# Kernel tuning notes

Hardware: AMD Instinct MI355X
Metric: run time of the kernel (lower is better)

## Reference

```python
"""Two-layer interleaved hybrid streaming-encoder trunk.

Layer i uses token mixer (i mod 2): layer 0 = stick-breaking attention, layer 1 =
Griffin RG-LRU recurrent block. Each layer is a Conformer-style macaron block:
  x = x + 1/2 * SwiGLU(RMSNorm(x))
  x = x + Mixer(RMSNorm(x))
  x = x + 1/2 * SwiGLU(RMSNorm(x))
All mixers are causal: stick-breaking reads only strictly earlier frames, and
the RG-LRU uses a left-padded depthwise conv plus a forward recurrence.

Input  x: (BATCH, SEQ, D_MODEL) float32
Output  : (BATCH, SEQ, D_MODEL)
"""
import math
import jax, jax.numpy as jnp
from jax import lax

D_MODEL = 1024
BATCH = 8
SEQ = 2048
DEPTH = 2

N_MIXERS = 2
SB_HEADS = 16
SB_HEAD_DIM = D_MODEL // SB_HEADS
Q_BLOCK = 128
LRU_WIDTH = D_MODEL
LRU_BLOCKS = 16
LRU_BLOCK_W = LRU_WIDTH // LRU_BLOCKS
LRU_C = 8.0
CONV_W = 4
D_FF = 2816
NORM_EPS = 1e-6


def rms_norm(x, gain):
    xf = x.astype(jnp.float32)
    y = xf * lax.rsqrt(jnp.mean(xf * xf, axis=-1, keepdims=True) + NORM_EPS)
    return (y * gain.astype(jnp.float32)).astype(x.dtype)


def swiglu(xn, w_in, w_out):
    gate, up = jnp.split(xn @ w_in, 2, axis=-1)
    return (jax.nn.silu(gate) * up) @ w_out


def stick_breaking_attention(xn, w_qkv, q_gain, k_gain, w_o):
    """A[t,s] = beta[t,s] * prod_{s<j<t} (1 - beta[t,j]), beta = sigmoid(q.k/sqrt(d)), s < t."""
    b, s, _ = xn.shape
    qkv = (xn @ w_qkv).reshape(b, s, 3, SB_HEADS, SB_HEAD_DIM)
    q = rms_norm(qkv[:, :, 0], q_gain).astype(jnp.float32).transpose(0, 2, 1, 3)
    k = rms_norm(qkv[:, :, 1], k_gain).astype(jnp.float32).transpose(0, 2, 1, 3)
    v = qkv[:, :, 2].astype(jnp.float32).transpose(0, 2, 1, 3)
    scale = 1.0 / math.sqrt(SB_HEAD_DIM)
    outs = []
    for blk in range(s // Q_BLOCK):
        lo = blk * Q_BLOCK
        hi = lo + Q_BLOCK
        z = jnp.einsum('bhqd,bhkd->bhqk', q[:, :, lo:hi], k[:, :, :hi]) * scale
        t_idx = lo + jnp.arange(Q_BLOCK)[:, None]
        s_idx = jnp.arange(hi)[None, :]
        mask = s_idx < t_idx
        log_beta = jax.nn.log_sigmoid(z)
        log_1m = jnp.where(mask, jax.nn.log_sigmoid(-z), 0.0)
        rev = lax.cumsum(log_1m, axis=3, reverse=True)
        rev_excl = jnp.concatenate([rev[..., 1:], jnp.zeros_like(rev[..., :1])], axis=-1)
        w = jnp.where(mask, jnp.exp(log_beta + rev_excl), 0.0)
        outs.append(jnp.einsum('bhqk,bhkd->bhqd', w, v[:, :, :hi]))
    o = jnp.concatenate(outs, axis=2)
    o = o.transpose(0, 2, 1, 3).reshape(b, s, SB_HEADS * SB_HEAD_DIM).astype(xn.dtype)
    return o @ w_o


def rglru_block(xn, w_in, conv_w, conv_b, w_r, b_r, w_i, b_i, lam, w_o):
    """Griffin recurrent block: GeLU gate branch * RG-LRU(conv(x branch))."""
    b, s, _ = xn.shape
    xb, yb = jnp.split(xn @ w_in, 2, axis=-1)
    y = jax.nn.gelu(yb, approximate=True)
    xpad = jnp.pad(xb, ((0, 0), (CONV_W - 1, 0), (0, 0)))
    xc = conv_b + sum(conv_w[j] * xpad[:, j:j + s] for j in range(CONV_W))
    xh = xc.reshape(b, s, LRU_BLOCKS, LRU_BLOCK_W)
    r = jax.nn.sigmoid(jnp.einsum('bsnc,ncd->bsnd', xh, w_r).reshape(b, s, LRU_WIDTH) + b_r)
    i = jax.nn.sigmoid(jnp.einsum('bsnc,ncd->bsnd', xh, w_i).reshape(b, s, LRU_WIDTH) + b_i)
    log_a = LRU_C * r.astype(jnp.float32) * jax.nn.log_sigmoid(lam.astype(jnp.float32))
    a = jnp.exp(log_a)
    mult = jnp.sqrt(-jnp.expm1(2.0 * log_a))
    u = mult * (i * xc).astype(jnp.float32)

    def combine(left, right):
        a_l, h_l = left
        a_r, h_r = right
        return a_l * a_r, a_r * h_l + h_r

    _, h = lax.associative_scan(combine, (a, u), axis=1)
    return (h.astype(xn.dtype) * y) @ w_o


def setup_inputs(seed: int = 0) -> dict:
    key = jax.random.key(seed)
    keys = iter(jax.random.split(key, 40))

    def normal(shape, scale):
        return jax.random.normal(next(keys), shape, jnp.float32) * scale

    def gain(n):
        return 1.0 + normal((n,), 0.02)

    def lam_init(n):
        a_c = jax.random.uniform(next(keys), (n,), jnp.float32, 0.9, 0.999)
        a = a_c ** (1.0 / LRU_C)
        return jnp.log(a) - jnp.log1p(-a)

    d, f, w = D_MODEL, D_FF, LRU_WIDTH
    p = {}
    p["x"] = normal((BATCH, SEQ, d), 1.0)
    p["l0_ff1_norm"] = gain(d)
    p["l0_ff1_w_in"] = normal((d, 2 * f), d ** -0.5)
    p["l0_ff1_w_out"] = normal((f, d), f ** -0.5)
    p["l0_mix_norm"] = gain(d)
    p["l0_sb_w_qkv"] = normal((d, 3 * SB_HEADS * SB_HEAD_DIM), d ** -0.5)
    p["l0_sb_q_norm"] = gain(SB_HEAD_DIM)
    p["l0_sb_k_norm"] = gain(SB_HEAD_DIM)
    p["l0_sb_w_o"] = normal((SB_HEADS * SB_HEAD_DIM, d), d ** -0.5)
    p["l0_ff2_norm"] = gain(d)
    p["l0_ff2_w_in"] = normal((d, 2 * f), d ** -0.5)
    p["l0_ff2_w_out"] = normal((f, d), f ** -0.5)
    p["l1_ff1_norm"] = gain(d)
    p["l1_ff1_w_in"] = normal((d, 2 * f), d ** -0.5)
    p["l1_ff1_w_out"] = normal((f, d), f ** -0.5)
    p["l1_mix_norm"] = gain(d)
    p["l1_lru_w_in"] = normal((d, 2 * w), d ** -0.5)
    p["l1_lru_conv_w"] = normal((CONV_W, w), CONV_W ** -0.5)
    p["l1_lru_conv_b"] = normal((w,), 0.01)
    p["l1_lru_w_r"] = normal((LRU_BLOCKS, LRU_BLOCK_W, LRU_BLOCK_W), LRU_BLOCK_W ** -0.5)
    p["l1_lru_b_r"] = normal((w,), 0.01)
    p["l1_lru_w_i"] = normal((LRU_BLOCKS, LRU_BLOCK_W, LRU_BLOCK_W), LRU_BLOCK_W ** -0.5)
    p["l1_lru_b_i"] = normal((w,), 0.01)
    p["l1_lru_lambda"] = lam_init(w)
    p["l1_lru_w_o"] = normal((w, d), w ** -0.5)
    p["l1_ff2_norm"] = gain(d)
    p["l1_ff2_w_in"] = normal((d, 2 * f), d ** -0.5)
    p["l1_ff2_w_out"] = normal((f, d), f ** -0.5)
    return p


def reference(x,
              l0_ff1_norm, l0_ff1_w_in, l0_ff1_w_out,
              l0_mix_norm, l0_sb_w_qkv, l0_sb_q_norm, l0_sb_k_norm, l0_sb_w_o,
              l0_ff2_norm, l0_ff2_w_in, l0_ff2_w_out,
              l1_ff1_norm, l1_ff1_w_in, l1_ff1_w_out,
              l1_mix_norm, l1_lru_w_in, l1_lru_conv_w, l1_lru_conv_b,
              l1_lru_w_r, l1_lru_b_r, l1_lru_w_i, l1_lru_b_i, l1_lru_lambda, l1_lru_w_o,
              l1_ff2_norm, l1_ff2_w_in, l1_ff2_w_out):
    ffn1 = [(l0_ff1_norm, l0_ff1_w_in, l0_ff1_w_out),
            (l1_ff1_norm, l1_ff1_w_in, l1_ff1_w_out)]
    ffn2 = [(l0_ff2_norm, l0_ff2_w_in, l0_ff2_w_out),
            (l1_ff2_norm, l1_ff2_w_in, l1_ff2_w_out)]
    mixers = [(l0_mix_norm, (l0_sb_w_qkv, l0_sb_q_norm, l0_sb_k_norm, l0_sb_w_o)),
              (l1_mix_norm, (l1_lru_w_in, l1_lru_conv_w, l1_lru_conv_b, l1_lru_w_r, l1_lru_b_r,
                             l1_lru_w_i, l1_lru_b_i, l1_lru_lambda, l1_lru_w_o))]
    for layer in range(DEPTH):
        n1, wi1, wo1 = ffn1[layer]
        x = x + 0.5 * swiglu(rms_norm(x, n1), wi1, wo1)
        mix_norm, mix_params = mixers[layer]
        xn = rms_norm(x, mix_norm)
        if layer % N_MIXERS == 0:
            x = x + stick_breaking_attention(xn, *mix_params)
        else:
            x = x + rglru_block(xn, *mix_params)
        n2, wi2, wo2 = ffn2[layer]
        x = x + 0.5 * swiglu(rms_norm(x, n2), wi2, wo2)
    return x
```

## Files before the change

kernel.hip:

```cpp
#include <hip/hip_runtime.h>
#include <hip/hip_cooperative_groups.h>
#include <cstdio>
#include <cstdint>
namespace cg = cooperative_groups;
__device__ __forceinline__ int lane_id_() { int l; asm volatile("v_mbcnt_lo_u32_b32 %0, -1, 0\n\tv_mbcnt_hi_u32_b32 %0, -1, %0" : "=v"(l)); return l; }
namespace pg8 {
#define PG8_LAS __attribute__((address_space(3)))
typedef unsigned short bf16_t;
typedef short bf16x8 __attribute__((ext_vector_type(8)));
typedef float f32x4 __attribute__((ext_vector_type(4)));
typedef unsigned u32x4 __attribute__((ext_vector_type(4)));
constexpr int BM = 256, BK = 64, HALF = 128, HTB = HALF * BK * 2  , STAGE_BYTES = 8 * HTB, NXCD = 8, WGM = 8;

__host__ __device__ __forceinline__ int lds_byte(int r, int c) { const int st = (r >> 4) * 2 + (c >> 5), rr = r & 15, cc = c & 31, ob = rr * 64 + cc * 2; return st * 1024 + (ob ^ (((ob >> 9) & 1) << 5)); }
__host__ __device__ __forceinline__ void stage_rc(int b, int& R, int& C) { const int st = b / 1024, sb = b % 1024, swz = sb ^ (((sb >> 9) & 1) << 5); R = (st >> 1) * 16 + swz / 64; C = (st & 1) * 32 + (swz % 64) / 2; }
__host__ __device__ __forceinline__ int perm32(int rho) { const int n = rho >> 4, i = rho & 15; return 8 * (i >> 2) + 4 * n + (i & 3); }

struct Unit { int pm, pn; };
struct Gemm { const bf16_t* A; const bf16_t* Bt; int M, N, K; };

struct StaticOrder {
    int nM, nN, nwg, G, c;
    __host__ __device__ void init(int M, int N, int G_, int c_) { nM = M / BM; nN = N / BM; nwg = nM * nN; G = G_; c = c_; }
    __host__ __device__ bool next(int i, Unit& u) const {
// ... 264 lines not shown
#pragma unroll
    for (int i = 0; i < 8; ++i) { LAS float* d = scr + (r0 + 8 * i) * 33 + 4 * c4; d[0] = v[i][0] * gv[i]; d[1] = v[i][1] * gv[i]; d[2] = v[i][2] * gv[i]; d[3] = v[i][3] * gv[i]; }
    asm volatile("s_waitcnt lgkmcnt(0)" ::: "memory");
    const int c = lane & 7;
#pragma unroll
    for (int j = 0; j < 4; ++j) { const int n = (lane >> 3) + 8 * j; const LAS float* s = scr + (8 * c) * 33 + n;
        v4u o; o.x = pk_bf16(s[0 * 33], s[1 * 33]); o.y = pk_bf16(s[2 * 33], s[3 * 33]); o.z = pk_bf16(s[4 * 33], s[5 * 33]); o.w = pk_bf16(s[6 * 33], s[7 * 33]);
        *(v4u*)(WT + (size_t)(drow0 + n) * K + k0 + 8 * c) = o; }
    asm volatile("s_waitcnt lgkmcnt(0)" ::: "memory");
}
template <bool SWIGLU> __device__ __forceinline__ void transpose_item(const float* W, const float* gain, int K, int N, bf16* WT, LAS float* scr, int item, int lane) {
    const int nblk = N / 32, kb = item / nblk, nb = item % nblk, n0 = 32 * nb;
    int drow0 = n0;
    if (SWIGLU) { const int up = n0 >= FF, f = up ? n0 - FF : n0; drow0 = 256 * (f >> 7) + (up ? 128 : 0) + (f & 127); }
    transpose_tile(W, gain, K, N, 64 * kb, n0, WT, drow0, scr, lane);
}

__device__ __forceinline__ void cvt_phase(const float* x, bf16* xn, float* ssq, int gw, int ngw, int lane) {
    for (int m = gw; m < M; m += ngw) {
        const f32x4* xr = (const f32x4*)(x + (size_t)m * D) + lane;
        f32x4 v[4]; float s = 0.f;
#pragma unroll
        for (int j = 0; j < 4; ++j) { v[j] = xr[64 * j]; s += (v[j].x * v[j].x + v[j].y * v[j].y) + (v[j].z * v[j].z + v[j].w * v[j].w); }
        s = wave_sum(s);
        if (lane == 0) ssq[m] = s;
        v2u* o = (v2u*)(xn + (size_t)m * D) + lane;
#pragma unroll
        for (int j = 0; j < 4; ++j) { v2u w; w.x = pk_bf16(v[j].x, v[j].y); w.y = pk_bf16(v[j].z, v[j].w); o[64 * j] = w; }
    }
}

constexpr int KP = 72;
constexpr float SB_EXIT = 40.0f * 1.44269504089f;
typedef short v4i16_t __attribute__((ext_vector_type(4)));
__device__ __forceinline__ v2u vtr(const LAS bf16* p) { return __builtin_bit_cast(v2u, __builtin_amdgcn_ds_read_tr16_b64_v4i16((LAS v4i16_t*)p)); }
__device__ __forceinline__ void attn_phase(LAS unsigned char* lds, const bf16* Q, const bf16* K, const bf16* V, bf16* O, const float* qg, const float* kg, int gw, int ngw, int wave_s) {
    int tid_ = wave_s * 64 + lane_id_(); asm volatile("" : "+v"(tid_));
    const int lane = tid_ & 63, w = __builtin_amdgcn_readfirstlane(tid_ >> 6), hi = lane >> 5, ql = lane & 31;
    LAS bf16* Ks = (LAS bf16*)(lds + w * (64 * KP * 2));
    LAS bf16* Vs = Ks + 32 * KP;
    const int skey = lane >> 3, sch = lane & 7;
    const LAS bf16* vtb = Vs + (4 * hi + ((lane & 15) >> 2)) * KP + 16 * ((lane >> 4) & 1) + 4 * (lane & 3);
    for (int wu = gw; wu < BATCH * NH * 64; wu += ngw) {
        const int qblk = wu & 63, bh = wu >> 6, b = bh >> 4, h = bh & 15;
        const int tq = 32 * qblk + ql;
        bf16x8 qf[4];
        {
            const bf16* qp = Q + (size_t)(b * SEQ + tq) * D + h * HD + 8 * hi;
            float qv[4][8]; float ss = 0.f;
#pragma unroll
            for (int s = 0; s < 4; ++s) { const v4u r = *(const v4u*)(qp + 16 * s);
                qv[s][0] = bf_lo(r.x); qv[s][1] = bf_hi(r.x); qv[s][2] = bf_lo(r.y); qv[s][3] = bf_hi(r.y); qv[s][4] = bf_lo(r.z); qv[s][5] = bf_hi(r.z); qv[s][6] = bf_lo(r.w); qv[s][7] = bf_hi(r.w);
#pragma unroll
                for (int j = 0; j < 8; ++j) ss += qv[s][j] * qv[s][j]; }
            ss += __shfl_xor(ss, 32);
            const float rs = (0.125f * LOG2E) * __builtin_amdgcn_rsqf(ss * (1.f / HD) + EPS);
#pragma unroll
            for (int s = 0; s < 4; ++s) { float gp[8];
#pragma unroll
                for (int j = 0; j < 8; ++j) gp[j] = qg[16 * s + 8 * hi + j] * kg[16 * s + 8 * hi + j];
                v4u p;
                p.x = pk_bf16(qv[s][0] * rs * gp[0], qv[s][1] * rs * gp[1]); p.y = pk_bf16(qv[s][2] * rs * gp[2], qv[s][3] * rs * gp[3]);
                p.z = pk_bf16(qv[s][4] * rs * gp[4], qv[s][5] * rs * gp[5]); p.w = pk_bf16(qv[s][6] * rs * gp[6], qv[s][7] * rs * gp[7]);
                qf[s] = __builtin_bit_cast(bf16x8, p); }
        }
        f32x16 o0, o1;
#pragma unroll
        for (int i = 0; i < 16; ++i) { o0[i] = 0.f; o1[i] = 0.f; }
        float R = 0.f;
        v4u krA[4], vrA[4], krB[4], vrB[4];
        int kb = qblk;
        const bf16* kbase = K + (size_t)(b * SEQ + skey) * D + h * HD + 8 * sch;
        const bf16* vbase = V + (size_t)(b * SEQ + skey) * D + h * HD + 8 * sch;
#define ATT_LOAD(KR, VR, KBL) do { _Pragma("unroll") for (int i = 0; i < 4; ++i) { KR[i] = *(const v4u*)(kbase + (size_t)(32 * (KBL) + 8 * i) * D); VR[i] = *(const v4u*)(vbase + (size_t)(32 * (KBL) + 8 * i) * D); } } while (0)
#define ATT_BLOCK(KR, VR, KBC) do { \
            _Pragma("unroll") for (int i = 0; i < 4; ++i) { \
                float kf[8] = {bf_lo(KR[i].x), bf_hi(KR[i].x), bf_lo(KR[i].y), bf_hi(KR[i].y), bf_lo(KR[i].z), bf_hi(KR[i].z), bf_lo(KR[i].w), bf_hi(KR[i].w)}; \
                float ss = 0.f; \
                _Pragma("unroll") for (int j = 0; j < 8; ++j) ss += kf[j] * kf[j]; \
                ss += __uint_as_float(__builtin_amdgcn_mov_dpp(__float_as_uint(ss), 0xB1, 0xF, 0xF, true)); ss += __uint_as_float(__builtin_amdgcn_mov_dpp(__float_as_uint(ss), 0x4E, 0xF, 0xF, true)); ss += __uint_as_float(__builtin_amdgcn_mov_dpp(__float_as_uint(ss), 0x141, 0xF, 0xF, true)); \
                const float rs = __builtin_amdgcn_rsqf(ss * (1.f / HD) + EPS); \
                v4u p_; p_.x = pk_bf16(kf[0] * rs, kf[1] * rs); p_.y = pk_bf16(kf[2] * rs, kf[3] * rs); \
                p_.z = pk_bf16(kf[4] * rs, kf[5] * rs); p_.w = pk_bf16(kf[6] * rs, kf[7] * rs); \
                *(LAS v4u*)(Ks + (skey + 8 * i) * KP + 8 * sch) = p_; \
                *(LAS v4u*)(Vs + (skey + 8 * i) * KP + 8 * sch) = VR[i]; \
            } \
            if ((KBC) >= 2) ATT_LOAD(KR, VR, (KBC) - 2); \
            f32x16 p; \
            _Pragma("unroll") for (int i = 0; i < 16; ++i) p[i] = 0.f; \
            _Pragma("unroll") for (int s = 0; s < 4; ++s) { const bf16x8 kf = *(const LAS bf16x8*)(Ks + ql * KP + 16 * s + 8 * hi); \
                p = __builtin_amdgcn_mfma_f32_32x32x16_bf16(kf, qf[s], p, 0, 0, 0); } \
            const bool diag = ((KBC) == qblk); \
            { \
                float sp[16], lb[16]; \
                _Pragma("unroll") for (int i = 0; i < 16; ++i) { \
                    const float z = p[i]; \
                    const float e = __builtin_amdgcn_exp2f(-fabsf(z)); \
                    const float l = __builtin_amdgcn_logf(1.0f + e); \
                    const int kl = 8 * (i >> 2) + 4 * hi + (i & 3); \
                    const bool valid = !diag || (kl < ql); \
                    sp[i] = valid ? fmaxf(z, 0.f) + l : 0.f; \
                    lb[i] = valid ? fminf(z, 0.f) - l : -1e30f; \
                } \
                float run = R; \
                _Pragma("unroll") for (int g = 3; g >= 0; --g) { \
                    const float Gm = (sp[4 * g] + sp[4 * g + 1]) + (sp[4 * g + 2] + sp[4 * g + 3]); \
                    const float Go = __shfl_xor(Gm, 32); \
                    const float aft = hi ? run : run + Go; \
                    const float e3 = aft, e2 = e3 + sp[4 * g + 3], e1 = e2 + sp[4 * g + 2], e0 = e1 + sp[4 * g + 1]; \
                    p[4 * g + 3] = __builtin_amdgcn_exp2f(lb[4 * g + 3] - e3); \
                    p[4 * g + 2] = __builtin_amdgcn_exp2f(lb[4 * g + 2] - e2); \
                    p[4 * g + 1] = __builtin_amdgcn_exp2f(lb[4 * g + 1] - e1); \
                    p[4 * g + 0] = __builtin_amdgcn_exp2f(lb[4 * g + 0] - e0); \
                    run += Gm + Go; \
                } \
                R = run; \
            } \
            _Pragma("unroll") for (int s2 = 0; s2 < 2; ++s2) { \
                v4u pa; pa.x = pk_bf16(p[8 * s2 + 0], p[8 * s2 + 1]); pa.y = pk_bf16(p[8 * s2 + 2], p[8 * s2 + 3]); \
                pa.z = pk_bf16(p[8 * s2 + 4], p[8 * s2 + 5]); pa.w = pk_bf16(p[8 * s2 + 6], p[8 * s2 + 7]); \
                const bf16x8 pav = __builtin_bit_cast(bf16x8, pa); \
                const LAS bf16* vp = vtb + (16 * s2) * KP; \
                v4u vb; { const v2u a_ = vtr(vp), c_ = vtr(vp + 8 * KP); vb.x = a_.x; vb.y = a_.y; vb.z = c_.x; vb.w = c_.y; } \
                o0 = __builtin_amdgcn_mfma_f32_32x32x16_bf16(pav, __builtin_bit_cast(bf16x8, vb), o0, 0, 0, 0); \
                { const v2u a_ = vtr(vp + 32), c_ = vtr(vp + 8 * KP + 32); vb.x = a_.x; vb.y = a_.y; vb.z = c_.x; vb.w = c_.y; } \
                o1 = __builtin_amdgcn_mfma_f32_32x32x16_bf16(pav, __builtin_bit_cast(bf16x8, vb), o1, 0, 0, 0); \
            } \
            done = ((KBC) == 0) || (__builtin_amdgcn_ballot_w64(R < SB_EXIT) == 0ull); \
        } while (0)
        ATT_LOAD(krA, vrA, kb);
        if (kb >= 1) ATT_LOAD(krB, vrB, kb - 1);
        for (;;) {
            bool done;
            ATT_BLOCK(krA, vrA, kb);
            if (done) break;
            ATT_BLOCK(krB, vrB, kb - 1);
            if (done) break;
            kb -= 2;
        }
#undef ATT_LOAD
#undef ATT_BLOCK
        {
            LAS bf16* Ot = Ks;
#pragma unroll
            for (int i = 0; i < 16; ++i) { const int r = 8 * (i >> 2) + 4 * hi + (i & 3);
                Ot[r * KP + ql] = (bf16)(pk_bf16(o0[i], 0.f) & 0xffffu); Ot[r * KP + 32 + ql] = (bf16)(pk_bf16(o1[i], 0.f) & 0xffffu); }
            bf16* op = O + (size_t)(b * SEQ + 32 * qblk + skey) * D + h * HD + 8 * sch;
#pragma unroll
            for (int i = 0; i < 4; ++i) *(v4u*)(op + (size_t)(8 * i) * D) = *(const LAS v4u*)(Ot + (skey + 8 * i) * KP + 8 * sch);
        }
    }
}

constexpr int LT = 128, NCH = SEQ / LT;
#define LDS_BARRIER() do { asm volatile("s_waitcnt lgkmcnt(0)" ::: "memory"); __builtin_amdgcn_s_barrier(); asm volatile("" ::: "memory"); } while (0)
__device__ __forceinline__ void lru_phase(LAS unsigned char* lds, const bf16* XB, const bf16* Y, bf16* HY, const bf16* WRt, const bf16* WIt,
        const float* convw, const float* convb, const float* br, const float* bi, const float* lam, unsigned long long* gran, int G, int bid, int wave_s) {
    int tid = wave_s * 64 + lane_id_(); asm volatile("" : "+v"(tid));
    const int lane = tid & 63, w = __builtin_amdgcn_readfirstlane(tid >> 6), hi = lane >> 5, ql = lane & 31;
    LAS float* xcF = (LAS float*)lds;
    LAS bf16* wL = (LAS bf16*)(lds + 32768);
    LAS bf16* xcB = (LAS bf16*)(lds + 65536);
    LAS float* segA = (LAS float*)(lds + 65536 + 128 * KP * 2);
    LAS float* segH = segA + 512;
    LAS float* pA = segH + 512;
    LAS float* pH = pA + 1024;
    LAS bf16* yL = (LAS bf16*)(lds + 65536 + 128 * KP * 2 + 16384);
    const int st = tid >> 3, cc = 8 * (tid & 7);
    LAS float* parL = (LAS float*)(lds + 118784);
    int n_loaded = -1;
    const int rb = w >> 1, cbk = w & 1, d = 32 * cbk + ql;
    v4u xt[2][4], yv[2];
#define LRU_LOAD_X(u_) do { const int ch_ = (u_) >> 7, bn_ = (u_) & 127, b_ = bn_ >> 4, n_ = bn_ & 15, t0_ = ch_ * LT, c0_ = 64 * n_; \
        _Pragma("unroll") for (int r = 0; r < 2; ++r) { yv[r] = *(const v4u*)(Y + (size_t)(b_ * SEQ + t0_ + st + 64 * r) * D + c0_ + cc); \
            _Pragma("unroll") for (int j = 0; j < 4; ++j) { const int ts = t0_ + st + 64 * r + j - 3; xt[r][j] = ts >= 0 ? *(const v4u*)(XB + (size_t)(b_ * SEQ + ts) * D + c0_ + cc) : (v4u){0u, 0u, 0u, 0u}; } } } while (0)
    if (bid < BATCH * 16 * NCH) LRU_LOAD_X(bid);
    for (int unit = bid; unit < BATCH * 16 * NCH; unit += G) {
        const int ch = unit >> 7, bn = unit & 127, b = bn >> 4, n = bn & 15;
        const int t0 = ch * LT, c0 = 64 * n;
        if (n != n_loaded) {
            LDS_BARRIER();
            if (tid < 256) parL[tid] = convw[(tid >> 6) * D + c0 + (tid & 63)];
            else if (tid < 320) parL[tid] = convb[c0 + tid - 256];
            else if (tid < 384) parL[tid] = br[c0 + tid - 320];
            else if (tid < 448) parL[tid] = bi[c0 + tid - 384];
            else { const float lm = lam[c0 + tid - 448]; parL[tid] = -8.0f * (fmaxf(-lm, 0.f) + __builtin_amdgcn_logf(1.0f + __builtin_amdgcn_exp2f(-fabsf(lm) * LOG2E)) * LN2); }
#pragma unroll
            for (int r = 0; r < 2; ++r) { const int e = tid + 512 * r, gate = e >> 9, row = (e >> 3) & 63, chk = e & 7;
                *(LAS v4u*)(wL + (gate * 64 + row) * KP + 8 * chk) = *(const v4u*)((gate ? WIt : WRt) + (size_t)n * 4096 + row * 64 + 8 * chk); }
            n_loaded = n;
        }
        LDS_BARRIER();
        {
            float cw[4][8], cb[8];
#pragma unroll
            for (int j = 0; j < 4; ++j) { const f32x4 c0v = *(const LAS f32x4*)(parL + j * 64 + cc), c1v = *(const LAS f32x4*)(parL + j * 64 + cc + 4);
                cw[j][0] = c0v[0]; cw[j][1] = c0v[1]; cw[j][2] = c0v[2]; cw[j][3] = c0v[3]; cw[j][4] = c1v[0]; cw[j][5] = c1v[1]; cw[j][6] = c1v[2]; cw[j][7] = c1v[3]; }
            { const f32x4 c0v = *(const LAS f32x4*)(parL + 256 + cc), c1v = *(const LAS f32x4*)(parL + 256 + cc + 4);
                cb[0] = c0v[0]; cb[1] = c0v[1]; cb[2] = c0v[2]; cb[3] = c0v[3]; cb[4] = c1v[0]; cb[5] = c1v[1]; cb[6] = c1v[2]; cb[7] = c1v[3]; }
#pragma unroll
            for (int r = 0; r < 2; ++r) {
                const int t = st + 64 * r;
                float acc[8];
#pragma unroll
                for (int e = 0; e < 8; ++e) acc[e] = cb[e];
#pragma unroll
                for (int j = 0; j < 4; ++j) {
                    const v4u x = xt[r][j];
                    acc[0] += cw[j][0] * bf_lo(x.x); acc[1] += cw[j][1] * bf_hi(x.x); acc[2] += cw[j][2] * bf_lo(x.y); acc[3] += cw[j][3] * bf_hi(x.y);
                    acc[4] += cw[j][4] * bf_lo(x.z); acc[5] += cw[j][5] * bf_hi(x.z); acc[6] += cw[j][6] * bf_lo(x.w); acc[7] += cw[j][7] * bf_hi(x.w);
                }
                *(LAS f32x4*)(xcF + t * 64 + cc) = (f32x4){acc[0], acc[1], acc[2], acc[3]}; *(LAS f32x4*)(xcF + t * 64 + cc + 4) = (f32x4){acc[4], acc[5], acc[6], acc[7]};
                v4u p; p.x = pk_bf16(acc[0], acc[1]); p.y = pk_bf16(acc[2], acc[3]); p.z = pk_bf16(acc[4], acc[5]); p.w = pk_bf16(acc[6], acc[7]);
                *(LAS v4u*)(xcB + t * KP + cc) = p;
                *(LAS v4u*)(yL + t * KP + cc) = yv[r];
            }
        }
        if (unit + G < BATCH * 16 * NCH) LRU_LOAD_X(unit + G);
        LDS_BARRIER();
        unsigned xa[2] = {0u, 0u}, xh[2] = {0u, 0u}, xt_[2] = {0u, 0u};
#pragma unroll
        for (int q = 0; q < 2; ++q) { const int kk = w + 8 * q;
            if (kk < ch) { const unsigned long long* g = gran + ((size_t)(b * NCH + kk) * D + c0 + lane) * 2;
                const unsigned long long ya = __hip_atomic_load(g, __ATOMIC_RELAXED, __HIP_MEMORY_SCOPE_AGENT), yh = __hip_atomic_load(g + 1, __ATOMIC_RELAXED, __HIP_MEMORY_SCOPE_AGENT);
                xa[q] = (unsigned)ya; xh[q] = (unsigned)yh; xt_[q] = (unsigned)(ya >> 32) & (unsigned)(yh >> 32); } }
        float av[16], uv[16];
        const int c = lane, sg = 2 * rb + hi, tb = 32 * rb + 16 * hi;
        {
            f32x16 pr, pi;
#pragma unroll
            for (int i = 0; i < 16; ++i) { pr[i] = 0.f; pi[i] = 0.f; }
            const int trow = 32 * rb + 16 * ((ql >> 2) & 1) + 4 * (ql >> 3) + (ql & 3);
#pragma unroll
            for (int s = 0; s < 4; ++s) {
                const bf16x8 af = *(const LAS bf16x8*)(xcB + trow * KP + 16 * s + 8 * hi);
                const bf16x8 wr_ = *(const LAS bf16x8*)(wL + d * KP + 16 * s + 8 * hi), wi_ = *(const LAS bf16x8*)(wL + (64 + d) * KP + 16 * s + 8 * hi);
                pr = __builtin_amdgcn_mfma_f32_32x32x16_bf16(af, wr_, pr, 0, 0, 0);
                pi = __builtin_amdgcn_mfma_f32_32x32x16_bf16(af, wi_, pi, 0, 0, 0);
            }
            const float brv = parL[320 + d], biv = parL[384 + d], ls8 = parL[448 + d];
            float A = 1.f, H = 0.f;
#pragma unroll
            for (int i = 0; i < 16; ++i) {
                const float r = pg8::fast_sigmoid(pr[i] + brv), ig = pg8::fast_sigmoid(pi[i] + biv);
                const float la = ls8 * r;
                const float a = __builtin_amdgcn_exp2f(la * LOG2E);
                const float mult = __builtin_amdgcn_sqrtf(fmaxf(1.0f - a * a, 0.f));
                const float u = mult * ig * xcF[(tb + i) * 64 + d];
                av[i] = a; uv[i] = u; H = a * H + u; A *= a;
            }
            segA[sg * 64 + d] = A; segH[sg * 64 + d] = H;
        }
        LDS_BARRIER();
        if (w == 0 && ch < NCH - 1) {
            float At = 1.f, Ht = 0.f;
#pragma unroll
            for (int s = 0; s < 8; ++s) { const float a = segA[s * 64 + c], hh = segH[s * 64 + c]; Ht = a * Ht + hh; At *= a; }
            unsigned long long* g = gran + ((size_t)(b * NCH + ch) * D + c0 + c) * 2;
            __hip_atomic_store(g, (1ull << 32) | (unsigned long long)__float_as_uint(At), __ATOMIC_RELAXED, __HIP_MEMORY_SCOPE_AGENT);
            __hip_atomic_store(g + 1, (1ull << 32) | (unsigned long long)__float_as_uint(Ht), __ATOMIC_RELAXED, __HIP_MEMORY_SCOPE_AGENT);
        }
#pragma unroll
        for (int q = 0; q < 2; ++q) { const int kk = w + 8 * q;
            if (kk < ch) {
                const unsigned long long* g = gran + ((size_t)(b * NCH + kk) * D + c0 + c) * 2;
                for (unsigned spins = 0; spins < (1u << 22); ++spins) {
                    if (__all(xt_[q] == 1u)) break;
                    __builtin_amdgcn_s_sleep(1);
                    const unsigned long long ya = __hip_atomic_load(g, __ATOMIC_RELAXED, __HIP_MEMORY_SCOPE_AGENT), yh = __hip_atomic_load(g + 1, __ATOMIC_RELAXED, __HIP_MEMORY_SCOPE_AGENT);
                    xa[q] = (unsigned)ya; xh[q] = (unsigned)yh; xt_[q] = (unsigned)(ya >> 32) & (unsigned)(yh >> 32); }
                pA[kk * 64 + c] = __uint_as_float(xa[q]); pH[kk * 64 + c] = __uint_as_float(xh[q]);
            } }
        LDS_BARRIER();
        {
            float h = 0.f;
            for (int kk = 0; kk < ch; ++kk) h = pA[kk * 64 + d] * h + pH[kk * 64 + d];
            for (int s = 0; s < 7; ++s) { if (s < sg) h = segA[s * 64 + d] * h + segH[s * 64 + d]; }
#pragma unroll
            for (int i = 0; i < 16; ++i) { const int t = tb + i; h = av[i] * h + uv[i];
                const float yv_ = __uint_as_float((unsigned)yL[t * KP + d] << 16);
                xcB[t * KP + d] = (bf16)(pk_bf16(h * yv_, 0.f) & 0xffffu); }
        }
        LDS_BARRIER();
#pragma unroll
        for (int r = 0; r < 2; ++r) *(v4u*)(HY + (size_t)(b * SEQ + t0 + st + 64 * r) * D + c0 + cc) = *(const LAS v4u*)(xcB + (st + 64 * r) * KP + cc);
    }
}

#define RLX_AGENT __ATOMIC_RELAXED, __HIP_MEMORY_SCOPE_AGENT
#define XB_TMO      128
#define XB_XCNT(j)  (256  + 64 * (j))
#define XB_XSUB(j)  (1280 + 64 * (j))
#define XB_XGEN(j)  (2304 + 64 * (j))
#define XB_TOP      3328
#define XB_TOPGEN   3392
#define XCD_BAR_WORDS 3456
#define XB_SPIN_CAP (1u << 18)

__device__ __forceinline__ unsigned xb_ld(unsigned* p)              { return __hip_atomic_load(p, __ATOMIC_RELAXED, __HIP_MEMORY_SCOPE_AGENT); }
__device__ __forceinline__ unsigned xb_add(unsigned* p, unsigned v) { return __hip_atomic_fetch_add(p, v, __ATOMIC_RELAXED, __HIP_MEMORY_SCOPE_AGENT); }
__device__ __forceinline__ unsigned xb_xcc_id() { return (unsigned)__builtin_amdgcn_s_getreg((3 << 11) | 20) & 0xFu; }
#define XB_SPIN(cond, bar) do { unsigned _sp = 0; while (cond) { __builtin_amdgcn_s_sleep(1); \
    if ((++_sp & 255u) == 0u) { if (xb_ld(&(bar)[XB_TMO])) break; if (_sp > XB_SPIN_CAP) { atomicAdd(&(bar)[XB_TMO], 1u); break; } } } } while (0)

struct XcdBarrier {
    unsigned* bar; unsigned x;
    volatile LAS unsigned* st;
};

__device__ __forceinline__ XcdBarrier xcd_barrier_post(unsigned* bar, volatile LAS unsigned* st, bool is_t0) {
    XcdBarrier b; b.bar = bar; b.x = xb_xcc_id(); b.st = st;
    if (is_t0) (void)xb_add(&bar[XB_XCNT(b.x)], 1u);
    return b;
}
__device__ __forceinline__ void xcd_barrier_complete(unsigned* bar, unsigned x, unsigned& nloc, unsigned& nx) {
    const unsigned G = gridDim.x * gridDim.y * gridDim.z;
    unsigned sum, cnt, mine, sp = 0u;
    for (;;) {
        sum = 0u; cnt = 0u; mine = 0u;
#pragma unroll
        for (unsigned j = 0; j < 16; ++j) { const unsigned c = xb_ld(&bar[XB_XCNT(j)]); sum += c; cnt += (c > 0u) ? 1u : 0u; mine = (j == x) ? c : mine; }
        if (sum == G) break;
        __builtin_amdgcn_s_sleep(1);
        if ((++sp & 255u) == 0u) { if (xb_ld(&bar[XB_TMO])) break; if (sp > XB_SPIN_CAP) { atomicAdd(&bar[XB_TMO], 1u); break; } }
    }
    nloc = mine > 0u ? mine : 1u; nx = cnt > 0u ? cnt : 1u;
}

__device__ __forceinline__ void xcd_barrier(const XcdBarrier& b, int wave_s) {
    asm volatile("s_waitcnt vmcnt(0)" ::: "memory");
    __syncthreads();
    if (wave_s == 0 && lane_id_() == 0) {
        unsigned* bar = b.bar;
        __builtin_amdgcn_s_waitcnt(0);
        unsigned nloc = b.st[0], nx = b.st[1];
        if (nloc == 0u) { xcd_barrier_complete(bar, b.x, nloc, nx); b.st[0] = nloc; b.st[1] = nx; }
        const unsigned old = xb_add(&bar[XB_XSUB(b.x)], 1u);
        const unsigned gen = old / nloc;
        if (old + 1u == (gen + 1u) * nloc) {
            __builtin_amdgcn_fence(__ATOMIC_RELEASE, "agent");
            asm volatile("s_waitcnt vmcnt(0)" ::: "memory");
            const unsigned og = xb_add(&bar[XB_TOP], 1u);
            const unsigned tg = og / nx;
            if (og + 1u == (tg + 1u) * nx) xb_add(&bar[XB_TOPGEN], 1u);
            else XB_SPIN(xb_ld(&bar[XB_TOPGEN]) == tg, bar);
            __builtin_amdgcn_fence(__ATOMIC_ACQUIRE, "agent");
            xb_add(&bar[XB_XGEN(b.x)], 1u);
            asm volatile("s_waitcnt vmcnt(0)" ::: "memory");
        } else {
            XB_SPIN(xb_ld(&bar[XB_XGEN(b.x)]) == gen, bar);
            __builtin_amdgcn_fence(__ATOMIC_ACQUIRE, "agent");
            asm volatile("s_waitcnt vmcnt(0)" ::: "memory");
        }
    }
    __syncthreads();
}

struct Args { const float* in[28]; float* out; unsigned char* ws; };
__global__ void __launch_bounds__(512, 2) fwd_megakernel(Args a) {
    extern __shared__ __attribute__((aligned(16))) unsigned char lds_raw[];
    cg::grid_group grid = cg::this_grid();
    LAS unsigned char* lds = (LAS unsigned char*)lds_raw;
    const int tid = threadIdx.x, lane = tid & 63, wave = __builtin_amdgcn_readfirstlane(tid >> 6);
    const int G = gridDim.x, bid = blockIdx.x;
    const int gw = bid * 8 + wave, ngw = G * 8;
    unsigned char* ws = a.ws;
    bf16* XN = (bf16*)(ws + WS_XN); bf16* ACT = (bf16*)(ws + WS_ACT);
    bf16* QB = ACT; bf16* KB = ACT + (size_t)M * D; bf16* VB = ACT + (size_t)2 * M * D;
    volatile LAS unsigned* MISC = (volatile LAS unsigned*)(lds + 131072 + 4096);
    if (tid < 2) MISC[tid] = 0u;
    __syncthreads();
    const XcdBarrier xbar = xcd_barrier_post((unsigned*)(ws + WS_CTL), MISC, tid == 0);

    float* SSQ = (float*)(ws + WS_SSQ);
#define SSQ_AT(s) (SSQ + (size_t)(s) * M)
    constexpr int I_IN = (D / 64) * (2 * FF / 32), I_OUT = (FF / 64) * (D / 32), I_QKV = (D / 64) * (3 * D / 32), I_SQ = (D / 64) * (D / 32), I_LIN = (D / 64) * (2 * D / 32), I_G = 16 * 2;
    constexpr int SEG0 = I_IN, SEG1 = SEG0 + I_OUT + I_QKV + I_SQ + I_IN, SEG2 = SEG1 + I_OUT + I_IN + I_OUT, SEG3 = SEG2 + I_LIN + I_SQ + 2 * I_G + I_IN + I_OUT;
#define FFW(f) (ws + W_FF0 + (size_t)(f) * (SZ_WIN + SZ_WOUT))
#define CONVERT_ITEMS(lo_, hi_, wk_, nwk_) do { LAS float* scr = (LAS float*)(lds + wave * 16384); int tl_ = lane_id_(); asm volatile("" : "+v"(tl_)); const int lane = tl_; \
        for (int it = (lo_) + (wk_); it < (hi_); it += (nwk_)) { int r = it; \
            if (r < I_IN) { transpose_item<true>(a.in[2], a.in[1], D, 2 * FF, (bf16*)FFW(0), scr, r, lane); continue; } r -= I_IN; \
            if (r < I_OUT) { transpose_item<false>(a.in[3], nullptr, FF, D, (bf16*)(FFW(0) + SZ_WIN), scr, r, lane); continue; } r -= I_OUT; \
            if (r < I_QKV) { transpose_item<false>(a.in[5], a.in[4], D, 3 * D, (bf16*)(ws + W_QKV), scr, r, lane); continue; } r -= I_QKV; \
            if (r < I_SQ) { transpose_item<false>(a.in[8], nullptr, D, D, (bf16*)(ws + W_O), scr, r, lane); continue; } r -= I_SQ; \
            if (r < I_IN) { transpose_item<true>(a.in[10], a.in[9], D, 2 * FF, (bf16*)FFW(1), scr, r, lane); continue; } r -= I_IN; \
            if (r < I_OUT) { transpose_item<false>(a.in[11], nullptr, FF, D, (bf16*)(FFW(1) + SZ_WIN), scr, r, lane); continue; } r -= I_OUT; \
            if (r < I_IN) { transpose_item<true>(a.in[13], a.in[12], D, 2 * FF, (bf16*)FFW(2), scr, r, lane); continue; } r -= I_IN; \
            if (r < I_OUT) { transpose_item<false>(a.in[14], nullptr, FF, D, (bf16*)(FFW(2) + SZ_WIN), scr, r, lane); continue; } r -= I_OUT; \
            if (r < I_LIN) { transpose_item<false>(a.in[16], a.in[15], D, 2 * D, (bf16*)(ws + W_LIN), scr, r, lane); continue; } r -= I_LIN; \
            if (r < I_SQ) { transpose_item<false>(a.in[24], nullptr, D, D, (bf16*)(ws + W_LO), scr, r, lane); continue; } r -= I_SQ; \
            if (r < I_G) { transpose_item<false>(a.in[19] + (size_t)(r >> 1) * 4096, nullptr, 64, 64, (bf16*)(ws + W_GR) + (size_t)(r >> 1) * 4096, scr, r & 1, lane); continue; } r -= I_G; \
            if (r < I_G) { transpose_item<false>(a.in[21] + (size_t)(r >> 1) * 4096, nullptr, 64, 64, (bf16*)(ws + W_GI) + (size_t)(r >> 1) * 4096, scr, r & 1, lane); continue; } r -= I_G; \
            if (r < I_IN) { transpose_item<true>(a.in[26], a.in[25], D, 2 * FF, (bf16*)FFW(3), scr, r, lane); continue; } r -= I_IN; \
            transpose_item<false>(a.in[27], nullptr, FF, D, (bf16*)(FFW(3) + SZ_WIN), scr, r, lane); } } while (0)
    const int ffn_units = (M / 256) * (2 * FF / 256), ffn_rounds = (ffn_units + G - 1) / G, idle_from = ffn_units - (ffn_rounds - 1) * G;
#define CONVERT_IN_TAIL(lo_, hi_) do { if (idle_from < G) { if (bid >= idle_from) CONVERT_ITEMS(lo_, hi_, (bid - idle_from) * 8 + wave, (G - idle_from) * 8); } \
        else CONVERT_ITEMS(lo_, hi_, gw, ngw); } while (0)
    {
        CONVERT_ITEMS(0, SEG0, gw, ngw);
        cvt_phase(a.in[0], XN, SSQ_AT(0), gw, ngw, lane);
        for (int i = bid * 512 + tid; i < 2 * BATCH * NCH * D; i += G * 512) ((unsigned long long*)(ws + WS_SUM))[i] = 0ull;
    }
#define SEAM() xcd_barrier(xbar, wave)
    if (a.ws == nullptr) grid.sync();
    SEAM();
#define GEMM(EPI, Aptr, Wptr, NN, KK, E) do { pg8::Gemm g{(Aptr), (const bf16*)(Wptr), M, (NN), (KK)}; pg8::StaticOrder S; S.init(M, (NN), G, bid); \
        pg8::gemm_phase<EPI, pg8::StaticOrder, true, true>(lds, g, S, (E), wave); } while (0)
#define FFN(widx, s_in, FIRST, LAST, TLO, THI) do { \
        { pg8::EpiSwiglu E{ACT, FF, SSQ_AT(s_in)}; GEMM(pg8::EpiSwiglu, XN, ws + W_FF0 + (size_t)(widx) * (SZ_WIN + SZ_WOUT), 2 * FF, D, E); } \
        if ((TLO) < (THI)) CONVERT_IN_TAIL(TLO, THI); \
        SEAM(); \
        { typedef pg8::EpiResid<FIRST, LAST, true> EpiR; EpiR E{a.in[0], a.out, XN, SSQ_AT((s_in) + 1)}; GEMM(EpiR, ACT, ws + W_FF0 + (size_t)(widx) * (SZ_WIN + SZ_WOUT) + SZ_WIN, D, FF, E); } \
        } while (0)

    FFN(0, 0, true, false, SEG0, SEG1);
    SEAM();
    { pg8::EpiSplit<99> E{ACT, (size_t)M * D, SSQ_AT(1)}; GEMM(pg8::EpiSplit<99>, XN, ws + W_QKV, 3 * D, D, E); }
    SEAM();
    { const int vcu = (G % 8 == 0) ? (bid % 8) * (G / 8) + bid / 8 : bid;
      attn_phase(lds, QB, KB, VB, QB, a.in[6], a.in[7], vcu * 8 + wave, ngw, wave); }
    SEAM();
    { typedef pg8::EpiResid<false, false, false> EpiR; EpiR E{a.in[0], a.out, XN, SSQ_AT(2)}; GEMM(EpiR, QB, ws + W_O, D, D, E); }
    SEAM();
    FFN(1, 2, false, false, SEG1, SEG2);
    SEAM();
    FFN(2, 3, false, false, SEG2, SEG3);
    SEAM();
    { pg8::EpiSplit<1> E{ACT, (size_t)M * D, SSQ_AT(4)}; GEMM(pg8::EpiSplit<1>, XN, ws + W_LIN, 2 * D, D, E); }
    SEAM();
    lru_phase(lds, QB, KB, VB, (const bf16*)(ws + W_GR), (const bf16*)(ws + W_GI), a.in[17], a.in[18], a.in[20], a.in[22], a.in[23], (unsigned long long*)(ws + WS_SUM), G, bid, wave);
    SEAM();
    { typedef pg8::EpiResid<false, false, false> EpiR; EpiR E{a.in[0], a.out, XN, SSQ_AT(5)}; GEMM(EpiR, VB, ws + W_LO, D, D, E); }
    SEAM();
    FFN(3, 5, false, true, 0, 0);
}

extern "C" void kernel_launch(void* const* d_in, const int* in_sizes, int n_in, void* d_out, int out_size, void* d_ws, size_t ws_size, hipStream_t stream) {
    static int grid = 0;
    if (grid == 0) {
        if (n_in != 28 || out_size != M * D || ws_size < WS_END) { fprintf(stderr, "kernel_launch: unexpected problem (n_in %d out %d ws %zu)\n", n_in, out_size, ws_size); grid = -1; return; }
        int dev = 0, cus = 0, per_cu = 0;
        hipGetDevice(&dev); hipDeviceGetAttribute(&cus, hipDeviceAttributeMultiprocessorCount, dev);
        if (hipFuncSetAttribute((const void*)fwd_megakernel, hipFuncAttributeMaxDynamicSharedMemorySize, LDS_BYTES) != hipSuccess) { fprintf(stderr, "kernel_launch: hipFuncSetAttribute failed\n"); grid = -1; return; }
        if (hipOccupancyMaxActiveBlocksPerMultiprocessor(&per_cu, (const void*)fwd_megakernel, 512, LDS_BYTES) != hipSuccess || per_cu < 1) { fprintf(stderr, "kernel_launch: occupancy query says %d\n", per_cu); per_cu = 1; }
        (void)hipGetLastError();
        grid = cus * per_cu;
    }
    if (grid < 0) return;
    if (hipMemsetAsync((char*)d_ws + WS_CTL, 0, CTL_ZERO_BYTES, stream) != hipSuccess) { fprintf(stderr, "memset failed\n"); return; }
    Args a{};
    for (int i = 0; i < 28; ++i) a.in[i] = (const float*)d_in[i];
    a.out = (float*)d_out; a.ws = (unsigned char*)d_ws;
    void* args[] = {&a};
    hipError_t e = hipLaunchCooperativeKernel((const void*)fwd_megakernel, dim3(grid), dim3(512), args, LDS_BYTES, stream);
    if (e != hipSuccess) fprintf(stderr, "cooperative launch failed: %s (grid %d)\n", hipGetErrorString(e), grid);
}
```

Measured before the change: 1.348 ms.

## Pair two query blocks per wave in stick-breaking attention to share K/V tiles

```diff
diff --git a/kernel.hip b/kernel.hip
--- a/kernel.hip
+++ b/kernel.hip
@@ -440,6 +440,122 @@
     }
 }
 
+__device__ __forceinline__ void attn_phase2(LAS unsigned char* lds, const bf16* Q, const bf16* K, const bf16* V, bf16* O, const float* qg, const float* kg, int gw, int ngw, int wave_s) {
+    int tid_ = wave_s * 64 + lane_id_(); asm volatile("" : "+v"(tid_));
+    const int lane = tid_ & 63, w = __builtin_amdgcn_readfirstlane(tid_ >> 6), hi = lane >> 5, ql = lane & 31;
+    LAS bf16* Ks = (LAS bf16*)(lds + w * (64 * KP * 2));
+    LAS bf16* Vs = Ks + 32 * KP;
+    const int skey = lane >> 3, sch = lane & 7;
+    const LAS bf16* vtb = Vs + (4 * hi + ((lane & 15) >> 2)) * KP + 16 * ((lane >> 4) & 1) + 4 * (lane & 3);
+    for (int wu = gw; wu < BATCH * NH * 32; wu += ngw) {
+        const int pq = wu & 31, bh = wu >> 5, b = bh >> 4, h = bh & 15;
+        const int qblk0 = 2 * pq, qblk1 = 2 * pq + 1;
+        bf16x8 qfa[4], qfb[4];
+#define ATT_LOADQ(QF, QBLK) do { \
+            const bf16* qp = Q + (size_t)(b * SEQ + 32 * (QBLK) + ql) * D + h * HD + 8 * hi; \
+            float qv[4][8]; float ss = 0.f; \
+            _Pragma("unroll") for (int s = 0; s < 4; ++s) { const v4u r = *(const v4u*)(qp + 16 * s); \
+                qv[s][0] = bf_lo(r.x); qv[s][1] = bf_hi(r.x); qv[s][2] = bf_lo(r.y); qv[s][3] = bf_hi(r.y); qv[s][4] = bf_lo(r.z); qv[s][5] = bf_hi(r.z); qv[s][6] = bf_lo(r.w); qv[s][7] = bf_hi(r.w); \
+                _Pragma("unroll") for (int j = 0; j < 8; ++j) ss += qv[s][j] * qv[s][j]; } \
+            ss += __shfl_xor(ss, 32); \
+            const float rs = (0.125f * LOG2E) * __builtin_amdgcn_rsqf(ss * (1.f / HD) + EPS); \
+            _Pragma("unroll") for (int s = 0; s < 4; ++s) { float gp[8]; \
+                _Pragma("unroll") for (int j = 0; j < 8; ++j) gp[j] = qg[16 * s + 8 * hi + j] * kg[16 * s + 8 * hi + j]; \
+                v4u p; \
+                p.x = pk_bf16(qv[s][0] * rs * gp[0], qv[s][1] * rs * gp[1]); p.y = pk_bf16(qv[s][2] * rs * gp[2], qv[s][3] * rs * gp[3]); \
+                p.z = pk_bf16(qv[s][4] * rs * gp[4], qv[s][5] * rs * gp[5]); p.w = pk_bf16(qv[s][6] * rs * gp[6], qv[s][7] * rs * gp[7]); \
+                QF[s] = __builtin_bit_cast(bf16x8, p); } } while (0)
+        ATT_LOADQ(qfa, qblk0);
+        ATT_LOADQ(qfb, qblk1);
+        f32x16 oa0, oa1, ob0, ob1;
+#pragma unroll
+        for (int i = 0; i < 16; ++i) { oa0[i] = 0.f; oa1[i] = 0.f; ob0[i] = 0.f; ob1[i] = 0.f; }
+        float Ra = 0.f, Rb = 0.f;
+        bool da = false, db = false;
+        v4u kr[4], vr[4];
+        int kb = qblk1;
+        const bf16* kbase = K + (size_t)(b * SEQ + skey) * D + h * HD + 8 * sch;
+        const bf16* vbase = V + (size_t)(b * SEQ + skey) * D + h * HD + 8 * sch;
+#pragma unroll
+        for (int i = 0; i < 4; ++i) { kr[i] = *(const v4u*)(kbase + (size_t)(32 * kb + 8 * i) * D); vr[i] = *(const v4u*)(vbase + (size_t)(32 * kb + 8 * i) * D); }
+#define ATT_TILE(QF, O0, O1, RR, DIAG) do { \
+            f32x16 p; \
+            _Pragma("unroll") for (int i = 0; i < 16; ++i) p[i] = 0.f; \
+            _Pragma("unroll") for (int s = 0; s < 4; ++s) { const bf16x8 kf = *(const LAS bf16x8*)(Ks + ql * KP + 16 * s + 8 * hi); \
+                p = __builtin_amdgcn_mfma_f32_32x32x16_bf16(kf, QF[s], p, 0, 0, 0); } \
+            const bool diag = (DIAG); \
+            { \
+                float sp[16], lb[16]; \
+                _Pragma("unroll") for (int i = 0; i < 16; ++i) { \
+                    const float z = p[i]; \
+                    const float e = __builtin_amdgcn_exp2f(-fabsf(z)); \
+                    const float l = __builtin_amdgcn_logf(1.0f + e); \
+                    const int kl = 8 * (i >> 2) + 4 * hi + (i & 3); \
+                    const bool valid = !diag || (kl < ql); \
+                    sp[i] = valid ? fmaxf(z, 0.f) + l : 0.f; \
+                    lb[i] = valid ? fminf(z, 0.f) - l : -1e30f; \
+                } \
+                float run = RR; \
+                _Pragma("unroll") for (int g = 3; g >= 0; --g) { \
+                    const float Gm = (sp[4 * g] + sp[4 * g + 1]) + (sp[4 * g + 2] + sp[4 * g + 3]); \
+                    const float Go = __shfl_xor(Gm, 32); \
+                    const float aft = hi ? run : run + Go; \
+                    const float e3 = aft, e2 = e3 + sp[4 * g + 3], e1 = e2 + sp[4 * g + 2], e0 = e1 + sp[4 * g + 1]; \
+                    p[4 * g + 3] = __builtin_amdgcn_exp2f(lb[4 * g + 3] - e3); \
+                    p[4 * g + 2] = __builtin_amdgcn_exp2f(lb[4 * g + 2] - e2); \
+                    p[4 * g + 1] = __builtin_amdgcn_exp2f(lb[4 * g + 1] - e1); \
+                    p[4 * g + 0] = __builtin_amdgcn_exp2f(lb[4 * g + 0] - e0); \
+                    run += Gm + Go; \
+                } \
+                RR = run; \
+            } \
+            _Pragma("unroll") for (int s2 = 0; s2 < 2; ++s2) { \
+                v4u pa; pa.x = pk_bf16(p[8 * s2 + 0], p[8 * s2 + 1]); pa.y = pk_bf16(p[8 * s2 + 2], p[8 * s2 + 3]); \
+                pa.z = pk_bf16(p[8 * s2 + 4], p[8 * s2 + 5]); pa.w = pk_bf16(p[8 * s2 + 6], p[8 * s2 + 7]); \
+                const bf16x8 pav = __builtin_bit_cast(bf16x8, pa); \
+                const LAS bf16* vp = vtb + (16 * s2) * KP; \
+                v4u vb; { const v2u a_ = vtr(vp), c_ = vtr(vp + 8 * KP); vb.x = a_.x; vb.y = a_.y; vb.z = c_.x; vb.w = c_.y; } \
+                O0 = __builtin_amdgcn_mfma_f32_32x32x16_bf16(pav, __builtin_bit_cast(bf16x8, vb), O0, 0, 0, 0); \
+                { const v2u a_ = vtr(vp + 32), c_ = vtr(vp + 8 * KP + 32); vb.x = a_.x; vb.y = a_.y; vb.z = c_.x; vb.w = c_.y; } \
+                O1 = __builtin_amdgcn_mfma_f32_32x32x16_bf16(pav, __builtin_bit_cast(bf16x8, vb), O1, 0, 0, 0); \
+            } \
+        } while (0)
+        for (;;) {
+#pragma unroll
+            for (int i = 0; i < 4; ++i) {
+                float kf[8] = {bf_lo(kr[i].x), bf_hi(kr[i].x), bf_lo(kr[i].y), bf_hi(kr[i].y), bf_lo(kr[i].z), bf_hi(kr[i].z), bf_lo(kr[i].w), bf_hi(kr[i].w)};
+                float ss = 0.f;
+#pragma unroll
+                for (int j = 0; j < 8; ++j) ss += kf[j] * kf[j];
+                ss += __uint_as_float(__builtin_amdgcn_mov_dpp(__float_as_uint(ss), 0xB1, 0xF, 0xF, true)); ss += __uint_as_float(__builtin_amdgcn_mov_dpp(__float_as_uint(ss), 0x4E, 0xF, 0xF, true)); ss += __uint_as_float(__builtin_amdgcn_mov_dpp(__float_as_uint(ss), 0x141, 0xF, 0xF, true));
+                const float rs = __builtin_amdgcn_rsqf(ss * (1.f / HD) + EPS);
+                v4u p_; p_.x = pk_bf16(kf[0] * rs, kf[1] * rs); p_.y = pk_bf16(kf[2] * rs, kf[3] * rs); p_.z = pk_bf16(kf[4] * rs, kf[5] * rs); p_.w = pk_bf16(kf[6] * rs, kf[7] * rs);
+                *(LAS v4u*)(Ks + (skey + 8 * i) * KP + 8 * sch) = p_;
+                *(LAS v4u*)(Vs + (skey + 8 * i) * KP + 8 * sch) = vr[i];
+            }
+            if (kb > 0) {
+#pragma unroll
+                for (int i = 0; i < 4; ++i) { kr[i] = *(const v4u*)(kbase + (size_t)(32 * (kb - 1) + 8 * i) * D); vr[i] = *(const v4u*)(vbase + (size_t)(32 * (kb - 1) + 8 * i) * D); }
+            }
+            if (!db) { ATT_TILE(qfb, ob0, ob1, Rb, kb == qblk1); db = (__builtin_amdgcn_ballot_w64(Rb < SB_EXIT) == 0ull); }
+            if (kb <= qblk0 && !da) { ATT_TILE(qfa, oa0, oa1, Ra, kb == qblk0); da = (__builtin_amdgcn_ballot_w64(Ra < SB_EXIT) == 0ull); }
+            if (kb == 0 || (da && db)) break;
+            --kb;
+        }
+#undef ATT_LOADQ
+#undef ATT_TILE
+#define ATT_STORE(O0, O1, QBLK) do { \
+            LAS bf16* Ot = Ks; \
+            _Pragma("unroll") for (int i = 0; i < 16; ++i) { const int r = 8 * (i >> 2) + 4 * hi + (i & 3); \
+                Ot[r * KP + ql] = (bf16)(pk_bf16(O0[i], 0.f) & 0xffffu); Ot[r * KP + 32 + ql] = (bf16)(pk_bf16(O1[i], 0.f) & 0xffffu); } \
+            bf16* op = O + (size_t)(b * SEQ + 32 * (QBLK) + skey) * D + h * HD + 8 * sch; \
+            _Pragma("unroll") for (int i = 0; i < 4; ++i) *(v4u*)(op + (size_t)(8 * i) * D) = *(const LAS v4u*)(Ot + (skey + 8 * i) * KP + 8 * sch); } while (0)
+        ATT_STORE(oa0, oa1, qblk0);
+        ATT_STORE(ob0, ob1, qblk1);
+#undef ATT_STORE
+    }
+}
+
 constexpr int LT = 128, NCH = SEQ / LT;
 #define LDS_BARRIER() do { asm volatile("s_waitcnt lgkmcnt(0)" ::: "memory"); __builtin_amdgcn_s_barrier(); asm volatile("" ::: "memory"); } while (0)
 __device__ __forceinline__ void lru_phase(LAS unsigned char* lds, const bf16* XB, const bf16* Y, bf16* HY, const bf16* WRt, const bf16* WIt,
@@ -644,8 +760,11 @@
     __syncthreads();
 }
 
+__device__ __forceinline__ int launder_s_(int k) { asm volatile("" : "+s"(k)); return k; }
 struct Args { const float* in[28]; float* out; unsigned char* ws; };
 __global__ void __launch_bounds__(512, 2) fwd_megakernel(Args a) {
+    const float* const* kin_ = (const float* const*)__builtin_amdgcn_kernarg_segment_ptr();
+#define AIN(k) (kin_[launder_s_(k)])
     extern __shared__ __attribute__((aligned(16))) unsigned char lds_raw[];
     cg::grid_group grid = cg::this_grid();
     LAS unsigned char* lds = (LAS unsigned char*)lds_raw;
@@ -667,26 +786,26 @@
 #define FFW(f) (ws + W_FF0 + (size_t)(f) * (SZ_WIN + SZ_WOUT))
 #define CONVERT_ITEMS(lo_, hi_, wk_, nwk_) do { LAS float* scr = (LAS float*)(lds + wave * 16384); int tl_ = lane_id_(); asm volatile("" : "+v"(tl_)); const int lane = tl_; \
         for (int it = (lo_) + (wk_); it < (hi_); it += (nwk_)) { int r = it; \
-            if (r < I_IN) { transpose_item<true>(a.in[2], a.in[1], D, 2 * FF, (bf16*)FFW(0), scr, r, lane); continue; } r -= I_IN; \
-            if (r < I_OUT) { transpose_item<false>(a.in[3], nullptr, FF, D, (bf16*)(FFW(0) + SZ_WIN), scr, r, lane); continue; } r -= I_OUT; \
-            if (r < I_QKV) { transpose_item<false>(a.in[5], a.in[4], D, 3 * D, (bf16*)(ws + W_QKV), scr, r, lane); continue; } r -= I_QKV; \
-            if (r < I_SQ) { transpose_item<false>(a.in[8], nullptr, D, D, (bf16*)(ws + W_O), scr, r, lane); continue; } r -= I_SQ; \
-            if (r < I_IN) { transpose_item<true>(a.in[10], a.in[9], D, 2 * FF, (bf16*)FFW(1), scr, r, lane); continue; } r -= I_IN; \
-            if (r < I_OUT) { transpose_item<false>(a.in[11], nullptr, FF, D, (bf16*)(FFW(1) + SZ_WIN), scr, r, lane); continue; } r -= I_OUT; \
-            if (r < I_IN) { transpose_item<true>(a.in[13], a.in[12], D, 2 * FF, (bf16*)FFW(2), scr, r, lane); continue; } r -= I_IN; \
-            if (r < I_OUT) { transpose_item<false>(a.in[14], nullptr, FF, D, (bf16*)(FFW(2) + SZ_WIN), scr, r, lane); continue; } r -= I_OUT; \
-            if (r < I_LIN) { transpose_item<false>(a.in[16], a.in[15], D, 2 * D, (bf16*)(ws + W_LIN), scr, r, lane); continue; } r -= I_LIN; \
-            if (r < I_SQ) { transpose_item<false>(a.in[24], nullptr, D, D, (bf16*)(ws + W_LO), scr, r, lane); continue; } r -= I_SQ; \
-            if (r < I_G) { transpose_item<false>(a.in[19] + (size_t)(r >> 1) * 4096, nullptr, 64, 64, (bf16*)(ws + W_GR) + (size_t)(r >> 1) * 4096, scr, r & 1, lane); continue; } r -= I_G; \
-            if (r < I_G) { transpose_item<false>(a.in[21] + (size_t)(r >> 1) * 4096, nullptr, 64, 64, (bf16*)(ws + W_GI) + (size_t)(r >> 1) * 4096, scr, r & 1, lane); continue; } r -= I_G; \
-            if (r < I_IN) { transpose_item<true>(a.in[26], a.in[25], D, 2 * FF, (bf16*)FFW(3), scr, r, lane); continue; } r -= I_IN; \
-            transpose_item<false>(a.in[27], nullptr, FF, D, (bf16*)(FFW(3) + SZ_WIN), scr, r, lane); } } while (0)
+            if (r < I_IN) { transpose_item<true>(AIN(2), AIN(1), D, 2 * FF, (bf16*)FFW(0), scr, r, lane); continue; } r -= I_IN; \
+            if (r < I_OUT) { transpose_item<false>(AIN(3), nullptr, FF, D, (bf16*)(FFW(0) + SZ_WIN), scr, r, lane); continue; } r -= I_OUT; \
+            if (r < I_QKV) { transpose_item<false>(AIN(5), AIN(4), D, 3 * D, (bf16*)(ws + W_QKV), scr, r, lane); continue; } r -= I_QKV; \
+            if (r < I_SQ) { transpose_item<false>(AIN(8), nullptr, D, D, (bf16*)(ws + W_O), scr, r, lane); continue; } r -= I_SQ; \
+            if (r < I_IN) { transpose_item<true>(AIN(10), AIN(9), D, 2 * FF, (bf16*)FFW(1), scr, r, lane); continue; } r -= I_IN; \
+            if (r < I_OUT) { transpose_item<false>(AIN(11), nullptr, FF, D, (bf16*)(FFW(1) + SZ_WIN), scr, r, lane); continue; } r -= I_OUT; \
+            if (r < I_IN) { transpose_item<true>(AIN(13), AIN(12), D, 2 * FF, (bf16*)FFW(2), scr, r, lane); continue; } r -= I_IN; \
+            if (r < I_OUT) { transpose_item<false>(AIN(14), nullptr, FF, D, (bf16*)(FFW(2) + SZ_WIN), scr, r, lane); continue; } r -= I_OUT; \
+            if (r < I_LIN) { transpose_item<false>(AIN(16), AIN(15), D, 2 * D, (bf16*)(ws + W_LIN), scr, r, lane); continue; } r -= I_LIN; \
+            if (r < I_SQ) { transpose_item<false>(AIN(24), nullptr, D, D, (bf16*)(ws + W_LO), scr, r, lane); continue; } r -= I_SQ; \
+            if (r < I_G) { transpose_item<false>(AIN(19) + (size_t)(r >> 1) * 4096, nullptr, 64, 64, (bf16*)(ws + W_GR) + (size_t)(r >> 1) * 4096, scr, r & 1, lane); continue; } r -= I_G; \
+            if (r < I_G) { transpose_item<false>(AIN(21) + (size_t)(r >> 1) * 4096, nullptr, 64, 64, (bf16*)(ws + W_GI) + (size_t)(r >> 1) * 4096, scr, r & 1, lane); continue; } r -= I_G; \
+            if (r < I_IN) { transpose_item<true>(AIN(26), AIN(25), D, 2 * FF, (bf16*)FFW(3), scr, r, lane); continue; } r -= I_IN; \
+            transpose_item<false>(AIN(27), nullptr, FF, D, (bf16*)(FFW(3) + SZ_WIN), scr, r, lane); } } while (0)
     const int ffn_units = (M / 256) * (2 * FF / 256), ffn_rounds = (ffn_units + G - 1) / G, idle_from = ffn_units - (ffn_rounds - 1) * G;
 #define CONVERT_IN_TAIL(lo_, hi_) do { if (idle_from < G) { if (bid >= idle_from) CONVERT_ITEMS(lo_, hi_, (bid - idle_from) * 8 + wave, (G - idle_from) * 8); } \
         else CONVERT_ITEMS(lo_, hi_, gw, ngw); } while (0)
     {
         CONVERT_ITEMS(0, SEG0, gw, ngw);
-        cvt_phase(a.in[0], XN, SSQ_AT(0), gw, ngw, lane);
+        cvt_phase(AIN(0), XN, SSQ_AT(0), gw, ngw, lane);
         for (int i = bid * 512 + tid; i < 2 * BATCH * NCH * D; i += G * 512) ((unsigned long long*)(ws + WS_SUM))[i] = 0ull;
     }
 #define SEAM() xcd_barrier(xbar, wave)
@@ -698,7 +817,7 @@
         { pg8::EpiSwiglu E{ACT, FF, SSQ_AT(s_in)}; GEMM(pg8::EpiSwiglu, XN, ws + W_FF0 + (size_t)(widx) * (SZ_WIN + SZ_WOUT), 2 * FF, D, E); } \
         if ((TLO) < (THI)) CONVERT_IN_TAIL(TLO, THI); \
         SEAM(); \
-        { typedef pg8::EpiResid<FIRST, LAST, true> EpiR; EpiR E{a.in[0], a.out, XN, SSQ_AT((s_in) + 1)}; GEMM(EpiR, ACT, ws + W_FF0 + (size_t)(widx) * (SZ_WIN + SZ_WOUT) + SZ_WIN, D, FF, E); } \
+        { typedef pg8::EpiResid<FIRST, LAST, true> EpiR; EpiR E{AIN(0), ((float*)AIN(28)), XN, SSQ_AT((s_in) + 1)}; GEMM(EpiR, ACT, ws + W_FF0 + (size_t)(widx) * (SZ_WIN + SZ_WOUT) + SZ_WIN, D, FF, E); } \
         } while (0)
 
     FFN(0, 0, true, false, SEG0, SEG1);
@@ -706,9 +825,9 @@
     { pg8::EpiSplit<99> E{ACT, (size_t)M * D, SSQ_AT(1)}; GEMM(pg8::EpiSplit<99>, XN, ws + W_QKV, 3 * D, D, E); }
     SEAM();
     { const int vcu = (G % 8 == 0) ? (bid % 8) * (G / 8) + bid / 8 : bid;
-      attn_phase(lds, QB, KB, VB, QB, a.in[6], a.in[7], vcu * 8 + wave, ngw, wave); }
-    SEAM();
-    { typedef pg8::EpiResid<false, false, false> EpiR; EpiR E{a.in[0], a.out, XN, SSQ_AT(2)}; GEMM(EpiR, QB, ws + W_O, D, D, E); }
+      attn_phase2(lds, QB, KB, VB, QB, AIN(6), AIN(7), vcu * 8 + wave, ngw, wave); }
+    SEAM();
+    { typedef pg8::EpiResid<false, false, false> EpiR; EpiR E{AIN(0), ((float*)AIN(28)), XN, SSQ_AT(2)}; GEMM(EpiR, QB, ws + W_O, D, D, E); }
     SEAM();
     FFN(1, 2, false, false, SEG1, SEG2);
     SEAM();
@@ -716,9 +835,9 @@
     SEAM();
     { pg8::EpiSplit<1> E{ACT, (size_t)M * D, SSQ_AT(4)}; GEMM(pg8::EpiSplit<1>, XN, ws + W_LIN, 2 * D, D, E); }
     SEAM();
-    lru_phase(lds, QB, KB, VB, (const bf16*)(ws + W_GR), (const bf16*)(ws + W_GI), a.in[17], a.in[18], a.in[20], a.in[22], a.in[23], (unsigned long long*)(ws + WS_SUM), G, bid, wave);
-    SEAM();
-    { typedef pg8::EpiResid<false, false, false> EpiR; EpiR E{a.in[0], a.out, XN, SSQ_AT(5)}; GEMM(EpiR, VB, ws + W_LO, D, D, E); }
+    lru_phase(lds, QB, KB, VB, (const bf16*)(ws + W_GR), (const bf16*)(ws + W_GI), AIN(17), AIN(18), AIN(20), AIN(22), AIN(23), (unsigned long long*)(ws + WS_SUM), G, bid, wave);
+    SEAM();
+    { typedef pg8::EpiResid<false, false, false> EpiR; EpiR E{AIN(0), ((float*)AIN(28)), XN, SSQ_AT(5)}; GEMM(EpiR, VB, ws + W_LO, D, D, E); }
     SEAM();
     FFN(3, 5, false, true, 0, 0);
 }
```

Result: no change. 1.335 ms (-1.0%).
